# Kernel optimization log

Measured on AMD Instinct MI355X. Metric: run time of the kernel, lower is better.

Reference implementation:

```python
"""Two-layer hybrid bidirectional encoder trunk.

Layer l (macaron, Conformer style):
  x = x + 1/2 * SwiGLU_1(RMSNorm(x))
  x = x + Mixer_l(RMSNorm(x))
  x = x + 1/2 * SwiGLU_2(RMSNorm(x))
Even layers: Mixer = [chunked gMLP spatial gating (A) | differential attention (B)]
  as parallel head groups behind one combined input projection and one output projection.
Odd layers:  Mixer = [multi-head latent attention (C) | GQA with 2-D axial rotary (D)]
  as parallel head groups behind one combined input projection and one output projection.
Input  x: (BATCH, SEQ, D_MODEL) float32.  Output: (BATCH, SEQ, D_MODEL).
"""
import jax, jax.numpy as jnp
from jax import lax
import numpy as np

D_MODEL = 1024
BATCH = 2
SEQ = 8192
DEPTH = 2

BLOCK_Q = 128
ROPE_THETA = 10000.0
GRID_W = 64
EPS = 1e-6
D_FF = 2816
N_EVEN = (DEPTH + 1) // 2
N_ODD = DEPTH // 2
GMLP_GROUPS = 8
GMLP_GROUP_DIM = 64
GMLP_CHUNK = 128
GMLP_WIDTH = GMLP_GROUPS * GMLP_GROUP_DIM
DIFF_HEADS = 4
DIFF_D = 64
DIFF_V = 2 * DIFF_D
MLA_HEADS = 8
MLA_Q_RANK = 256
MLA_KV_RANK = 128
MLA_NOPE = 64
MLA_ROPE = 32
MLA_V = 64
GQA_Q_HEADS = 8
GQA_KV_HEADS = 2
GQA_GROUP = GQA_Q_HEADS // GQA_KV_HEADS
GQA_DIM = 64

EVEN_IN = 2 * GMLP_WIDTH + 2 * DIFF_HEADS * 2 * DIFF_D + DIFF_HEADS * DIFF_V
EVEN_OUT = GMLP_WIDTH + DIFF_HEADS * DIFF_V
ODD_IN = (MLA_Q_RANK + MLA_KV_RANK + MLA_ROPE
          + GQA_Q_HEADS * GQA_DIM + 2 * GQA_KV_HEADS * GQA_DIM)
ODD_OUT = MLA_HEADS * MLA_V + GQA_Q_HEADS * GQA_DIM


def rmsnorm(x, g):
    xf = x.astype(jnp.float32)
    y = xf * lax.rsqrt(jnp.mean(xf * xf, axis=-1, keepdims=True) + EPS)
    return (y * g.astype(jnp.float32)).astype(x.dtype)


def rope_angles(pos, dim):
    inv = ROPE_THETA ** (-jnp.arange(0, dim, 2, dtype=jnp.float32) / dim)
    ang = pos.astype(jnp.float32)[:, None] * inv[None, :]
    return jnp.cos(ang), jnp.sin(ang)


def apply_rope(x, cos, sin):
    shape = (cos.shape[0],) + (1,) * (x.ndim - 3) + (cos.shape[-1],)
    c = cos.reshape(shape)
    s = sin.reshape(shape)
    xf = x.astype(jnp.float32)
    x1, x2 = jnp.split(xf, 2, axis=-1)
    return jnp.concatenate([x1 * c - x2 * s, x1 * s + x2 * c], axis=-1).astype(x.dtype)


def axial_rope(x, row_cs, col_cs):
    half = x.shape[-1] // 2
    return jnp.concatenate([apply_rope(x[..., :half], *row_cs),
                            apply_rope(x[..., half:], *col_cs)], axis=-1)


def to_blocks(t):
    b, s = t.shape[:2]
    t = t.reshape((b, s // BLOCK_Q, BLOCK_Q) + t.shape[2:])
    return jnp.moveaxis(t, 1, 0)


def from_blocks(t):
    t = jnp.moveaxis(t, 0, 1)
    return t.reshape((t.shape[0], t.shape[1] * t.shape[2]) + t.shape[3:])


def gqa_attention(q, k, v):
    scale = q.shape[-1] ** -0.5

    def blk(qb):
        s = jnp.einsum('bqhgd,bshd->bhgqs', qb, k).astype(jnp.float32) * scale
        p = jax.nn.softmax(s, axis=-1).astype(v.dtype)
        return jnp.einsum('bhgqs,bshe->bqhge', p, v)

    return from_blocks(lax.map(blk, to_blocks(q)))


def swiglu(h, w_gu, w_down):
    g, u = jnp.split(h @ w_gu, 2, axis=-1)
    return (jax.nn.silu(g) * u) @ w_down


def mixer_gmlp(u, v, sgu_norm, w_s, b_s):
    b, s, _ = v.shape
    vc = v.reshape(b, s // GMLP_CHUNK, GMLP_CHUNK, GMLP_GROUPS, GMLP_GROUP_DIM)
    vc = rmsnorm(vc, sgu_norm)
    mixed = jnp.einsum('gij,bcjgd->bcigd', w_s, vc) + b_s.T[:, :, None]
    return u * mixed.reshape(b, s, GMLP_WIDTH)


def mixer_diff(q, k, v, q_norm, k_norm, lam_q1, lam_k1, lam_q2, lam_k2,
               sub_norm, lam_init, cos, sin):
    b, s = q.shape[:2]
    q = apply_rope(rmsnorm(q, q_norm), cos, sin)
    k = apply_rope(rmsnorm(k, k_norm), cos, sin)
    f32 = jnp.float32
    lam = (jnp.exp(jnp.sum(lam_q1.astype(f32) * lam_k1.astype(f32)))
           - jnp.exp(jnp.sum(lam_q2.astype(f32) * lam_k2.astype(f32))) + lam_init)
    scale = DIFF_D ** -0.5

    def blk(qb):
        sc = jnp.einsum('bqhmd,bshmd->bhmqs', qb, k).astype(f32) * scale
        p = jax.nn.softmax(sc, axis=-1)
        w = (p[:, :, 0] - lam * p[:, :, 1]).astype(v.dtype)
        return jnp.einsum('bhqs,bshe->bqhe', w, v)

    o = from_blocks(lax.map(blk, to_blocks(q)))
    o = rmsnorm(o, sub_norm) * (1.0 - lam_init)
    return o.reshape(b, s, DIFF_HEADS * DIFF_V)


def setup_inputs(seed: int = 0) -> dict:
    key = jax.random.key(seed)
    ks = iter(jax.random.split(key, 40))
    f32 = jnp.float32

    def w(shape, fan_in):
        return jax.random.normal(next(ks), shape, f32) * (fan_in ** -0.5)

    def gain(shape):
        return 1.0 + 0.02 * jax.random.normal(next(ks), shape, f32)

    def small(shape, scale):
        return scale * jax.random.normal(next(ks), shape, f32)

    d = D_MODEL
    return {
        "x": jax.random.normal(next(ks), (BATCH, SEQ, d), f32),
        "ffn1_norm": gain((DEPTH, d)),
        "ffn1_w_gu": w((DEPTH, d, 2 * D_FF), d),
        "ffn1_w_down": w((DEPTH, D_FF, d), D_FF),
        "ffn2_norm": gain((DEPTH, d)),
        "ffn2_w_gu": w((DEPTH, d, 2 * D_FF), d),
        "ffn2_w_down": w((DEPTH, D_FF, d), D_FF),
        "ev_norm": gain((N_EVEN, d)),
        "ev_w_in": w((N_EVEN, d, EVEN_IN), d),
        "ev_sgu_norm": gain((N_EVEN, GMLP_GROUPS, GMLP_GROUP_DIM)),
        "ev_w_s": w((N_EVEN, GMLP_GROUPS, GMLP_CHUNK, GMLP_CHUNK), GMLP_CHUNK),
        "ev_b_s": gain((N_EVEN, GMLP_GROUPS, GMLP_CHUNK)),
        "ev_q_norm": gain((N_EVEN, DIFF_D)),
        "ev_k_norm": gain((N_EVEN, DIFF_D)),
        "ev_lam_q1": small((N_EVEN, DIFF_D), 0.1),
        "ev_lam_k1": small((N_EVEN, DIFF_D), 0.1),
        "ev_lam_q2": small((N_EVEN, DIFF_D), 0.1),
        "ev_lam_k2": small((N_EVEN, DIFF_D), 0.1),
        "ev_sub_norm": gain((N_EVEN, DIFF_V)),
        "ev_w_out": w((N_EVEN, EVEN_OUT, d), EVEN_OUT),
        "od_norm": gain((N_ODD, d)),
        "od_w_in": w((N_ODD, d, ODD_IN), d),
        "od_cq_norm": gain((N_ODD, MLA_Q_RANK)),
        "od_ckv_norm": gain((N_ODD, MLA_KV_RANK)),
        "od_w_uq": w((N_ODD, MLA_Q_RANK, MLA_HEADS * (MLA_NOPE + MLA_ROPE)), MLA_Q_RANK),
        "od_w_ukv": w((N_ODD, MLA_KV_RANK, MLA_HEADS * (MLA_NOPE + MLA_V)), MLA_KV_RANK),
        "od_mla_q_norm": gain((N_ODD, MLA_NOPE + MLA_ROPE)),
        "od_mla_k_norm": gain((N_ODD, MLA_NOPE + MLA_ROPE)),
        "od_gqa_q_norm": gain((N_ODD, GQA_DIM)),
        "od_gqa_k_norm": gain((N_ODD, GQA_DIM)),
        "od_w_out": w((N_ODD, ODD_OUT, d), ODD_OUT),
    }


def reference(x, ffn1_norm, ffn1_w_gu, ffn1_w_down, ffn2_norm, ffn2_w_gu, ffn2_w_down,
              ev_norm, ev_w_in, ev_sgu_norm, ev_w_s, ev_b_s, ev_q_norm, ev_k_norm,
              ev_lam_q1, ev_lam_k1, ev_lam_q2, ev_lam_k2, ev_sub_norm, ev_w_out,
              od_norm, od_w_in, od_cq_norm, od_ckv_norm, od_w_uq, od_w_ukv,
              od_mla_q_norm, od_mla_k_norm, od_gqa_q_norm, od_gqa_k_norm, od_w_out):
    b, s, _ = x.shape
    rows = s // GRID_W
    pos = jnp.arange(s, dtype=jnp.int32)
    row_idx = jnp.repeat(jnp.arange(rows, dtype=jnp.int32), GRID_W)
    col_idx = jnp.tile(jnp.arange(GRID_W, dtype=jnp.int32), rows)
    cs_full = rope_angles(pos, DIFF_D)
    cs_mla = rope_angles(pos, MLA_ROPE)
    cs_row = rope_angles(row_idx, GQA_DIM // 2)
    cs_col = rope_angles(col_idx, GQA_DIM // 2)

    for l in range(DEPTH):
        x = x + 0.5 * swiglu(rmsnorm(x, ffn1_norm[l]), ffn1_w_gu[l], ffn1_w_down[l])
        if l % 2 == 0:
            i = l // 2
            proj = rmsnorm(x, ev_norm[i]) @ ev_w_in[i]
            a_uv, bq, bk, bv = jnp.split(
                proj, [2 * GMLP_WIDTH, 2 * GMLP_WIDTH + 2 * DIFF_HEADS * DIFF_D,
                       2 * GMLP_WIDTH + 4 * DIFF_HEADS * DIFF_D], axis=-1)
            u, v = jnp.split(jax.nn.gelu(a_uv), 2, axis=-1)
            out_a = mixer_gmlp(u, v, ev_sgu_norm[i], ev_w_s[i], ev_b_s[i])
            lam_init = 0.8 - 0.6 * float(np.exp(-0.3 * l))
            out_b = mixer_diff(
                bq.reshape(b, s, DIFF_HEADS, 2, DIFF_D),
                bk.reshape(b, s, DIFF_HEADS, 2, DIFF_D),
                bv.reshape(b, s, DIFF_HEADS, DIFF_V),
                ev_q_norm[i], ev_k_norm[i], ev_lam_q1[i], ev_lam_k1[i],
                ev_lam_q2[i], ev_lam_k2[i], ev_sub_norm[i], lam_init, *cs_full)
            mix = jnp.concatenate([out_a, out_b], axis=-1) @ ev_w_out[i]
        else:
            i = l // 2
            proj = rmsnorm(x, od_norm[i]) @ od_w_in[i]
            o1 = MLA_Q_RANK
            o2 = o1 + MLA_KV_RANK
            o3 = o2 + MLA_ROPE
            o4 = o3 + GQA_Q_HEADS * GQA_DIM
            o5 = o4 + GQA_KV_HEADS * GQA_DIM
            c_q, c_kv, k_pe, gq, gk, gv = jnp.split(proj, [o1, o2, o3, o4, o5], axis=-1)
            q = (rmsnorm(c_q, od_cq_norm[i]) @ od_w_uq[i]).reshape(
                b, s, MLA_HEADS, MLA_NOPE + MLA_ROPE)
            kv = (rmsnorm(c_kv, od_ckv_norm[i]) @ od_w_ukv[i]).reshape(
                b, s, MLA_HEADS, MLA_NOPE + MLA_V)
            k_nope, v_c = jnp.split(kv, [MLA_NOPE], axis=-1)
            k = jnp.concatenate(
                [k_nope, jnp.broadcast_to(k_pe[:, :, None, :], (b, s, MLA_HEADS, MLA_ROPE))],
                axis=-1)
            q = rmsnorm(q, od_mla_q_norm[i])
            k = rmsnorm(k, od_mla_k_norm[i])
            q = jnp.concatenate([q[..., :MLA_NOPE], apply_rope(q[..., MLA_NOPE:], *cs_mla)], axis=-1)
            k = jnp.concatenate([k[..., :MLA_NOPE], apply_rope(k[..., MLA_NOPE:], *cs_mla)], axis=-1)
            out_c = gqa_attention(q[:, :, :, None, :], k, v_c).reshape(b, s, MLA_HEADS * MLA_V)
            qd = rmsnorm(gq.reshape(b, s, GQA_KV_HEADS, GQA_GROUP, GQA_DIM), od_gqa_q_norm[i])
            kd = rmsnorm(gk.reshape(b, s, GQA_KV_HEADS, GQA_DIM), od_gqa_k_norm[i])
            vd = gv.reshape(b, s, GQA_KV_HEADS, GQA_DIM)
            qd = axial_rope(qd, cs_row, cs_col)
            kd = axial_rope(kd, cs_row, cs_col)
            out_d = gqa_attention(qd, kd, vd).reshape(b, s, GQA_Q_HEADS * GQA_DIM)
            mix = jnp.concatenate([out_c, out_d], axis=-1) @ od_w_out[i]
        x = x + mix
        x = x + 0.5 * swiglu(rmsnorm(x, ffn2_norm[l]), ffn2_w_gu[l], ffn2_w_down[l])
    return x
```

## Files before the change

kernel.hip:

```cpp
#include <hip/hip_runtime.h>
#include <hip/hip_cooperative_groups.h>
#include <stdint.h>
#include <stdio.h>
#include <type_traits>
namespace cg = cooperative_groups;

typedef unsigned short bf16_t;
typedef __attribute__((ext_vector_type(8))) short bf16x8;
typedef __attribute__((ext_vector_type(16))) float f32x16;
typedef __attribute__((ext_vector_type(4))) float f32x4;
typedef __attribute__((ext_vector_type(4))) unsigned u32x4;
typedef __attribute__((ext_vector_type(2))) unsigned u32x2;
typedef float f32x2_t __attribute__((ext_vector_type(2)));
typedef __bf16 bf16x2_t __attribute__((ext_vector_type(2)));

constexpr int T = 16384, S = 8192, DM = 1024, DFF = 2816;
constexpr float EPS = 1e-6f;
constexpr float LOG2E = 1.4426950408889634f;

constexpr size_t O_CTL = 0;
constexpr size_t O_COS64 = 16384;
constexpr size_t O_SIN64 = O_COS64 + (size_t)8192 * 32 * 4;
constexpr size_t O_COS32 = O_SIN64 + (size_t)8192 * 32 * 4;
constexpr size_t O_SIN32 = O_COS32 + (size_t)8192 * 16 * 4;
// ... 842 lines not shown
#pragma unroll
          for (int n = 0; n < 2; ++n)
#pragma unroll
            for (int c = 0; c < 4; ++c) {
              u32x2 w; w.x = pk2(acc[ai][bj][0][n][c] * rs[0], acc[ai][bj][1][n][c] * rs[1]); w.y = pk2(acc[ai][bj][2][n][c] * rs[2], acc[ai][bj][3][n][c] * rs[3]);
              *(u32x2*)(dst + (unsigned)(32 * bj + 4 * n + c) * S) = w;
            }
        asm volatile("" ::: "memory");
        continue;
      }
#pragma unroll
      for (int m = 0; m < 4; ++m) {
        const int tok = row0 + ai * 128 + m, bb = tok >> 13, pos = tok & (S - 1);
        float v[2][8];
#pragma unroll
        for (int bj = 0; bj < 2; ++bj)
#pragma unroll
          for (int n = 0; n < 2; ++n)
#pragma unroll
            for (int c = 0; c < 4; ++c) v[bj][4 * n + c] = acc[ai][bj][m][n][c] * rs[m];
        if (gi < 6) {
          float ss = 0.f;
#pragma unroll
          for (int bj = 0; bj < 2; ++bj)
#pragma unroll
            for (int e = 0; e < 8; ++e) ss += v[bj][e] * v[bj][e];
          ss = grp_sum(ss);
          if (fq == 0) ssq2[(unsigned)tok * 8 + gi] = ss;
          bf16_t* dst = (gi < 4) ? cq + (unsigned)tok * 256 + gi * 64 + 8 * fq : ckv + (unsigned)tok * 128 + (gi - 4) * 64 + 8 * fq;
          st8_bf16(dst, v[0]); st8_bf16(dst + 32, v[1]);
        } else if (gi == 6) {
          float* dst = kpe + (unsigned)tok * 32 + 8 * fq;
          *(f32x4*)dst = (f32x4){v[0][0], v[0][1], v[0][2], v[0][3]}; *(f32x4*)(dst + 4) = (f32x4){v[0][4], v[0][5], v[0][6], v[0][7]};
        } else if (gi < 17) {
          const bool isq = gi < 15; const float* gn = isq ? gq_norm : gk_norm;
          float ss = 0.f;
#pragma unroll
          for (int bj = 0; bj < 2; ++bj)
#pragma unroll
            for (int e = 0; e < 8; ++e) ss += v[bj][e] * v[bj][e];
          const float rn = rsqrtf(grp_sum(ss) * (1.f / 64.f) + EPS) * (isq ? 0.125f * LOG2E : 1.f);
          float kk = 0.f;
#pragma unroll
          for (int bj = 0; bj < 2; ++bj) {
            const unsigned ao = (unsigned)(bj == 0 ? (pos >> 6) : (pos & 63)) * 16 + 8 * (fq & 1);
            const f32x4 c0 = *(const f32x4*)(cos32 + ao), c1 = *(const f32x4*)(cos32 + ao + 4), s0 = *(const f32x4*)(sin32 + ao), s1 = *(const f32x4*)(sin32 + ao + 4);
#pragma unroll
            for (int e = 0; e < 8; ++e) {
              const float own = v[bj][e] * rn * gn[32 * bj + 8 * fq + e];
              const float oth = lane32_partner(own, lane);
              const float cc = e < 4 ? c0[e & 3] : c1[e & 3], sn = e < 4 ? s0[e & 3] : s1[e & 3];
              v[bj][e] = (fq < 2) ? own * cc - oth * sn : oth * sn + own * cc;
              kk += v[bj][e] * v[bj][e];
            }
          }
          bf16_t* dst = isq ? qd + ((unsigned)(bb * 8 + (gi - 7)) * S + pos) * 64 + 8 * fq : kd + ((unsigned)(bb * 2 + (gi - 15)) * S + pos) * 64 + 8 * fq;
          st8_bf16(dst, v[0]); st8_bf16(dst + 32, v[1]);
          if (!isq) kmx_run = fmaxf(kmx_run, grp_sum(kk));
        } else {
          bf16_t* dst = vtd + ((unsigned)(bb * 2 + (gi - 17)) * 64 + 8 * fq) * S + pos;
#pragma unroll
          for (int bj = 0; bj < 2; ++bj)
#pragma unroll
            for (int e = 0; e < 8; ++e) dst[(unsigned)(32 * bj + e) * S] = f2bf(v[bj][e]);
        }
        if (m & 1) asm volatile("" ::: "memory");
      }
    }
    if (gi == 15 || gi == 16) wave_atomic_max_pos(kmx_run, kmax2 + 32 + ((u.pm * 256) >> 13) * 2 + (gi - 15));
  }
};

template <int DQK, int DV>
__device__ __forceinline__ void attn_pass(const bf16_t* __restrict__ qh, const bf16_t* __restrict__ kh, const bf16_t* __restrict__ vth, int q0, char* smem, f32x16 (&o)[DV / 32], float kmax) {
  constexpr int KP = (DQK + 8) * 2, VP = 144, KSB = 64 * KP, VSB = DV * VP;
  constexpr int CK = DQK / 8, TKC = 64 * CK, NKC = (TKC + 511) / 512, NVC = DV / 64, NKS = DQK / 16, NEB = DV / 32, NT = S / 64;
  char* sK = smem; char* sV = smem + 2 * KSB;
  int tid = threadIdx.x; asm volatile("" : "+v"(tid));
  const int lane = tid & 63, wid = tid >> 6, r = lane & 31, h = lane >> 5;
  bf16x8 qf[NKS];
  {
    const bf16_t* qrow = qh + (size_t)(q0 + 32 * wid + r) * DQK + 8 * h;
#pragma unroll
    for (int ks = 0; ks < NKS; ++ks) qf[ks] = *(const bf16x8*)(qrow + 16 * ks);
  }
  int klo[NKC], vlo[NVC];
  const bf16_t* vg0 = vth + (size_t)(tid >> 3) * S + (tid & 7) * 8;
  const bool k1 = (TKC % 512 == 0) || (tid < TKC % 512);
#pragma unroll
  for (int j = 0; j < NKC; ++j) { const int c = tid + 512 * j; klo[j] = (c / CK) * KP + (c % CK) * 16; }
#pragma unroll
  for (int j = 0; j < NVC; ++j) { const int c = tid + 512 * j; vlo[j] = (c >> 3) * VP + (c & 7) * 16; }
  u32x4 rk[NKC], rv[NVC], rk1[NKC];
  const int rot = (int)((blockIdx.x >> 3) * 4u) & (NT - 1);
#define LOADK(dst, t) do { _Pragma("unroll") for (int j = 0; j < NKC; ++j) if (j == 0 || k1) dst[j] = *(const u32x4*)(kh + (size_t)(((t) + rot) & (NT - 1)) * 64 * DQK + (size_t)(tid + 512 * j) * 8); } while (0)
#define LOADV(dst, t) do { _Pragma("unroll") for (int j = 0; j < NVC; ++j) dst[j] = *(const u32x4*)(vg0 + (size_t)(64 * j) * S + (size_t)(((t) + rot) & (NT - 1)) * 64); } while (0)
#define STOREK(src, slot) do { _Pragma("unroll") for (int j = 0; j < NKC; ++j) if (j == 0 || k1) *(u32x4*)(sK + (slot) * KSB + klo[j]) = src[j]; } while (0)
#define STOREV(src, slot) do { _Pragma("unroll") for (int j = 0; j < NVC; ++j) *(u32x4*)(sV + (slot) * VSB + vlo[j]) = src[j]; } while (0)
  LOADK(rk, 0); LOADV(rv, 0); LOADK(rk1, 1);
#pragma unroll
  for (int eb = 0; eb < NEB; ++eb)
#pragma unroll
    for (int i = 0; i < 16; ++i) o[eb][i] = 0.f;
  float l_run = 0.f;
  f32x16 negm;
  {
    float qq = 0.f;
#pragma unroll
    for (int ks = 0; ks < NKS; ++ks)
#pragma unroll
      for (int j = 0; j < 8; ++j) { const float t = bf2f((unsigned short)qf[ks][j]); qq += t * t; }
    { auto rr = __builtin_amdgcn_permlane32_swap(__float_as_uint(qq), __float_as_uint(qq), false, false); qq = __uint_as_float(rr[0]) + __uint_as_float(rr[1]); }
    const float mref = sqrtf(qq) * kmax * 1.01f + 0.01f;
#pragma unroll
    for (int i = 0; i < 16; ++i) negm[i] = -mref;
  }
  __syncthreads();
  STOREK(rk, 0); STOREV(rv, 0); STOREK(rk1, 1);
  LOADK(rk, 2); LOADV(rv, 1);
  const int kofs = swz23(r) * KP + 16 * h, vofs = r * VP + 16 * h;
  __syncthreads();
  f32x16 sA, sB;
#define QKT(SD, slot) do { const char* kb0_ = sK + (slot) * KSB + kofs; \
    { const bf16x8 a0 = *(const bf16x8*)(kb0_), a1 = *(const bf16x8*)(kb0_ + 32 * KP); SD##0 = MFMA(a0, qf[0], negm); SD##1 = MFMA(a1, qf[0], negm); } \
    _Pragma("unroll") for (int ks = 1; ks < NKS; ++ks) { const bf16x8 a0 = *(const bf16x8*)(kb0_ + ks * 32), a1 = *(const bf16x8*)(kb0_ + 32 * KP + ks * 32); \
      SD##0 = MFMA(a0, qf[ks], SD##0); SD##1 = MFMA(a1, qf[ks], SD##1); } } while (0)
  f32x16 sA0, sA1, sB0, sB1;
  QKT(sA, 0);
#define STEP(SC, SN, t) do { \
    __syncthreads(); \
    if ((t) + 2 < NT) { STOREK(rk, (t) & 1); } \
    if ((t) + 1 < NT) { STOREV(rv, ((t) + 1) & 1); } \
    if ((t) + 3 < NT) { LOADK(rk, (t) + 3); } \
    if ((t) + 2 < NT) { LOADV(rv, (t) + 2); } \
    if ((t) + 1 < NT) { QKT(SN, ((t) + 1) & 1); } \
    float rsum0 = 0.f, rsum1 = 0.f; \
    _Pragma("unroll") for (int i = 0; i < 16; ++i) { SC##0[i] = fexp2(SC##0[i]); SC##1[i] = fexp2(SC##1[i]); rsum0 += SC##0[i]; rsum1 += SC##1[i]; } \
    l_run += rsum0 + rsum1; \
    bf16x8 pf[2][2]; \
    { u32x4 w; \
      w.x = pk2(SC##0[0], SC##0[1]); w.y = pk2(SC##0[2], SC##0[3]); w.z = pk2(SC##0[4], SC##0[5]); w.w = pk2(SC##0[6], SC##0[7]); pf[0][0] = __builtin_bit_cast(bf16x8, w); \
      w.x = pk2(SC##0[8], SC##0[9]); w.y = pk2(SC##0[10], SC##0[11]); w.z = pk2(SC##0[12], SC##0[13]); w.w = pk2(SC##0[14], SC##0[15]); pf[0][1] = __builtin_bit_cast(bf16x8, w); \
      w.x = pk2(SC##1[0], SC##1[1]); w.y = pk2(SC##1[2], SC##1[3]); w.z = pk2(SC##1[4], SC##1[5]); w.w = pk2(SC##1[6], SC##1[7]); pf[1][0] = __builtin_bit_cast(bf16x8, w); \
      w.x = pk2(SC##1[8], SC##1[9]); w.y = pk2(SC##1[10], SC##1[11]); w.z = pk2(SC##1[12], SC##1[13]); w.w = pk2(SC##1[14], SC##1[15]); pf[1][1] = __builtin_bit_cast(bf16x8, w); } \
    const char* vb0_ = sV + ((t) & 1) * VSB + vofs; \
    _Pragma("unroll") for (int kb = 0; kb < 2; ++kb) \
      _Pragma("unroll") for (int s2 = 0; s2 < 2; ++s2) \
        _Pragma("unroll") for (int eb = 0; eb < NEB; ++eb) { \
          const bf16x8 a = *(const bf16x8*)(vb0_ + eb * 32 * VP + (32 * kb + 16 * s2) * 2); \
          o[eb] = MFMA(a, pf[kb][s2], o[eb]); } \
  } while (0)
#pragma unroll
  for (int ks = 0; ks < NKS; ++ks) asm volatile("" :: "v"(qf[ks]));
  if (__builtin_amdgcn_readfirstlane(tid >> 6) >= 4) __builtin_amdgcn_s_setprio(1);
#pragma unroll 1
  for (int kt = 0; kt < NT; kt += 2) {
    STEP(sA, sB, kt);
    STEP(sB, sA, kt + 1);
  }
  __builtin_amdgcn_s_setprio(0);
#undef STEP
#undef QKT
#undef LOADK
#undef LOADV
#undef STOREK
#undef STOREV
  float ltot;
  { auto rr = __builtin_amdgcn_permlane32_swap(__float_as_uint(l_run), __float_as_uint(l_run), false, false); ltot = __uint_as_float(rr[0]) + __uint_as_float(rr[1]); }
  const float linv = frcp(ltot);
#pragma unroll
  for (int eb = 0; eb < NEB; ++eb)
#pragma unroll
    for (int i = 0; i < 16; ++i) o[eb][i] *= linv;
}

__device__ __forceinline__ void store_o64(bf16_t* dst, const f32x16 (&o)[2], int h) {
#pragma unroll
  for (int eb = 0; eb < 2; ++eb)
#pragma unroll
    for (int i4 = 0; i4 < 4; ++i4) { u32x2 w; w.x = pk2(o[eb][4 * i4], o[eb][4 * i4 + 1]); w.y = pk2(o[eb][4 * i4 + 2], o[eb][4 * i4 + 3]); *(u32x2*)(dst + 32 * eb + 8 * i4 + 4 * h) = w; }
}

__device__ __forceinline__ int srccol(int mapid, int b) {
  if (mapid >= 5) { const int pn = b >> 3, bj = (b >> 2) & 1, wc = b & 3; return srccol(mapid == 5 ? 0 : 2, 2 * (4 * pn + wc) + bj); }
  if (mapid == 0) return 32 * b;
  if (mapid == 1) { const int pn = b >> 3, w = b & 7; return ((w >> 2) ? 2816 : 0) + 128 * pn + 32 * (w & 3); }
  if (mapid == 2) { if (b < 13) return 32 * b; if (b == 13) return -1; if (b < 38) return 416 + 32 * (b - 14); return -1; }
  const int hd = b >> 2, sub = b & 3; return sub < 3 ? hd * 96 + 32 * sub : -1;
}
__device__ __forceinline__ unsigned pk2h(float lo, float hi) { typedef _Float16 h2_t __attribute__((ext_vector_type(2))); const h2_t v = {(_Float16)lo, (_Float16)hi}; return __builtin_bit_cast(unsigned, v); }
template <int KB, bool F16 = false>
__device__ __forceinline__ void conv_matrix(const float* __restrict__ src, int ldsrc, int K, bf16_t* __restrict__ dst, int nblk, int mapid, const float* __restrict__ gain, float* tile, int wb = -1, int wn = 0) {
  if (wb < 0) { wb = blockIdx.x; wn = gridDim.x; }
  const int kblks = K / KB, nunits = (nblk >> 1) * kblks; int tid = threadIdx.x; asm volatile("" : "+v"(tid));
#pragma unroll 1
  for (int u = wb; u < nunits; u += wn) {
    const int nb = u / kblks, kb = u % kblks;
    const int c = tid & 63, kr = tid >> 6;
    const int sc = srccol(mapid, nb * 2 + (c >> 5));
    float v[KB / 8];
    if (sc >= 0) {
      const float* sp = src + (size_t)(kb * KB + kr) * ldsrc + sc + (c & 31);
#pragma unroll
      for (int p = 0; p < KB / 8; ++p) v[p] = sp[(size_t)(p * 8) * ldsrc];
      if (gain) {
#pragma unroll
        for (int p = 0; p < KB / 8; ++p) v[p] *= gain[kb * KB + p * 8 + kr];
      }
    } else {
#pragma unroll
      for (int p = 0; p < KB / 8; ++p) v[p] = 0.f;
    }
    __syncthreads();
#pragma unroll
    for (int p = 0; p < KB / 8; ++p) tile[(p * 8 + kr) * 65 + c] = v[p];
    __syncthreads();
    const int nr = tid >> 3, kc = tid & 7;
#pragma unroll
    for (int q = 0; q < KB / 64; ++q) {
      const float* tp = tile + (q * 64 + kc * 8) * 65 + nr;
      u32x4 w;
      if constexpr (F16) { w.x = pk2h(tp[0], tp[65]); w.y = pk2h(tp[130], tp[195]); w.z = pk2h(tp[260], tp[325]); w.w = pk2h(tp[390], tp[455]); }
      else { w.x = pk2(tp[0], tp[65]); w.y = pk2(tp[130], tp[195]); w.z = pk2(tp[260], tp[325]); w.w = pk2(tp[390], tp[455]); }
      *(u32x4*)(dst + (size_t)(nb * 64 + nr) * K + kb * KB + q * 64 + kc * 8) = w;
    }
  }
}

#define XB_TMO      128
#define XB_XCNT(j)  (256  + 64 * (j))
#define XB_XSUB(j)  (1280 + 64 * (j))
#define XB_XGEN(j)  (2304 + 64 * (j))
#define XB_TOP      3328
#define XB_TOPGEN   3392
#define XCD_BAR_WORDS 3456
#define XB_SPIN_CAP (1u << 18)
#define LAS __attribute__((address_space(3)))
__device__ __forceinline__ unsigned xb_ld(unsigned* p)              { return __hip_atomic_load(p, __ATOMIC_RELAXED, __HIP_MEMORY_SCOPE_AGENT); }
__device__ __forceinline__ unsigned xb_add(unsigned* p, unsigned v) { return __hip_atomic_fetch_add(p, v, __ATOMIC_RELAXED, __HIP_MEMORY_SCOPE_AGENT); }
__device__ __forceinline__ unsigned xb_xcc_id() { return (unsigned)__builtin_amdgcn_s_getreg((3 << 11) | 20) & 0xFu; }
#define XB_SPIN(cond, bar) do { unsigned _sp = 0; while (cond) { __builtin_amdgcn_s_sleep(1); \
    if ((++_sp & 255u) == 0u) { if (xb_ld(&(bar)[XB_TMO])) break; if (_sp > XB_SPIN_CAP) { atomicAdd(&(bar)[XB_TMO], 1u); break; } } } } while (0)
struct XcdBarrier { unsigned* bar; unsigned x; volatile LAS unsigned* st; };
__device__ __forceinline__ XcdBarrier xcd_barrier_post(unsigned* bar, volatile LAS unsigned* st) {
    XcdBarrier b; b.bar = bar; b.x = xb_xcc_id(); b.st = st;
    if (threadIdx.x == 0) (void)xb_add(&bar[XB_XCNT(b.x)], 1u);
    return b;
}
__device__ __forceinline__ void xcd_barrier_complete(unsigned* bar, unsigned x, unsigned& nloc, unsigned& nx) {
    const unsigned G = gridDim.x * gridDim.y * gridDim.z;
    unsigned sum, cnt, mine, sp = 0u;
    for (;;) {
        sum = 0u; cnt = 0u; mine = 0u;
#pragma unroll
        for (unsigned j = 0; j < 16; ++j) { const unsigned c = xb_ld(&bar[XB_XCNT(j)]); sum += c; cnt += (c > 0u) ? 1u : 0u; mine = (j == x) ? c : mine; }
        if (sum == G) break;
        __builtin_amdgcn_s_sleep(1);
        if ((++sp & 255u) == 0u) { if (xb_ld(&bar[XB_TMO])) break; if (sp > XB_SPIN_CAP) { atomicAdd(&bar[XB_TMO], 1u); break; } }
    }
    nloc = mine > 0u ? mine : 1u; nx = cnt > 0u ? cnt : 1u;
}
__device__ __forceinline__ void xcd_barrier(const XcdBarrier& b) {
    asm volatile("s_waitcnt vmcnt(0)" ::: "memory");
    __syncthreads();
    if (threadIdx.x == 0) {
        unsigned* bar = b.bar;
        __builtin_amdgcn_s_waitcnt(0);
        unsigned nloc = b.st[0], nx = b.st[1];
        if (nloc == 0u) { xcd_barrier_complete(bar, b.x, nloc, nx); b.st[0] = nloc; b.st[1] = nx; }
        const unsigned old = xb_add(&bar[XB_XSUB(b.x)], 1u);
        const unsigned gen = old / nloc;
        if (old + 1u == (gen + 1u) * nloc) {
            __builtin_amdgcn_fence(__ATOMIC_RELEASE, "agent");
            asm volatile("s_waitcnt vmcnt(0)" ::: "memory");
            const unsigned og = xb_add(&bar[XB_TOP], 1u);
            const unsigned tg = og / nx;
            if (og + 1u == (tg + 1u) * nx) xb_add(&bar[XB_TOPGEN], 1u);
            else XB_SPIN(xb_ld(&bar[XB_TOPGEN]) == tg, bar);
            __builtin_amdgcn_fence(__ATOMIC_ACQUIRE, "agent");
            xb_add(&bar[XB_XGEN(b.x)], 1u);
            asm volatile("s_waitcnt vmcnt(0)" ::: "memory");
        } else {
            XB_SPIN(xb_ld(&bar[XB_XGEN(b.x)]) == gen, bar);
            __builtin_amdgcn_fence(__ATOMIC_ACQUIRE, "agent");
            asm volatile("s_waitcnt vmcnt(0)" ::: "memory");
        }
    }
    __syncthreads();
}

__global__ void __launch_bounds__(512, 2) mega_fwd(Params p_arg) {
  typedef const __attribute__((address_space(4))) Params* KParamsPtr;
  KParamsPtr pptr = (KParamsPtr)__builtin_amdgcn_kernarg_segment_ptr(); asm volatile("" : "+s"(pptr));
  const __attribute__((address_space(4))) Params& p = *pptr;
  __shared__ __attribute__((aligned(16))) char smem[147456 + 16];
  cg::grid_group grid = cg::this_grid();
  if (p.flags) grid.sync();
  if (threadIdx.x == 0) { *(volatile LAS unsigned*)(smem + 147456) = 0u; *(volatile LAS unsigned*)(smem + 147460) = 0u; }
  __syncthreads();
  const XcdBarrier xbar = xcd_barrier_post((unsigned*)(p.ws + O_CTL), (volatile LAS unsigned*)(smem + 147456));
  char* ws = p.ws;
  float* cos64 = (float*)(ws + O_COS64); float* sin64 = (float*)(ws + O_SIN64);
  float* cos32 = (float*)(ws + O_COS32); float* sin32 = (float*)(ws + O_SIN32);
  float* ssq = (float*)(ws + O_SSQ); float* ssq2 = (float*)(ws + O_SSQ2); float* kpe = (float*)(ws + O_KPE);
  bf16_t* xb = (bf16_t*)(ws + O_XB); bf16_t* hbuf = (bf16_t*)(ws + O_H); bf16_t* mix = (bf16_t*)p.out; _Float16* x16 = (_Float16*)(ws + O_X16);
  const int G = gridDim.x;

  {
    float* tile = (float*)smem;
    const bool defer = (G == 256);
    for (int l = 0; l < (defer ? 1 : 2); ++l) {
      conv_matrix<256, true>(p.ffn1_w_gu + (size_t)l * 1024 * 5632, 5632, 1024, (bf16_t*)(ws + O_WGU + (size_t)(2 * l) * SZ_WGU), 176, 1, p.ffn1_norm + l * 1024, tile);
      conv_matrix<256, true>(p.ffn2_w_gu + (size_t)l * 1024 * 5632, 5632, 1024, (bf16_t*)(ws + O_WGU + (size_t)(2 * l + 1) * SZ_WGU), 176, 1, p.ffn2_norm + l * 1024, tile);
      conv_matrix<256>(p.ffn1_w_down + (size_t)l * 2816 * 1024, 1024, 2816, (bf16_t*)(ws + O_WDN + (size_t)(2 * l) * SZ_WDN), 32, 0, nullptr, tile);
      conv_matrix<256>(p.ffn2_w_down + (size_t)l * 2816 * 1024, 1024, 2816, (bf16_t*)(ws + O_WDN + (size_t)(2 * l + 1) * SZ_WDN), 32, 0, nullptr, tile);
    }
    conv_matrix<256, true>(p.ev_w_in, 2560, 1024, (bf16_t*)(ws + O_WEVIN), 80, 5, p.ev_norm, tile);
    conv_matrix<256>(p.ev_w_out, 1024, 1024, (bf16_t*)(ws + O_WEVOUT), 32, 0, nullptr, tile);
    if (!defer) {
      conv_matrix<256, true>(p.od_w_in, 1184, 1024, (bf16_t*)(ws + O_WODIN), 40, 6, p.od_norm, tile);
      conv_matrix<256>(p.od_w_uq, 768, 256, (bf16_t*)(ws + O_WUQ), 32, 3, p.od_cq_norm, tile);
      conv_matrix<128>(p.od_w_ukv, 1024, 128, (bf16_t*)(ws + O_WUKV), 32, 0, p.od_ckv_norm, tile);
      conv_matrix<256>(p.od_w_out, 1024, 1024, (bf16_t*)(ws + O_WODOUT), 32, 0, nullptr, tile);
    }
    int tid = threadIdx.x; asm volatile("" : "+v"(tid));
    const int lane = tid & 63, wid = tid >> 6;
    const int gt = blockIdx.x * 512 + tid, nth = G * 512;
    { bf16_t* wss = (bf16_t*)(ws + O_WSS);
      for (int i = gt; i < 8 * 128 * 128 / 4; i += nth) { const f32x4 v = *(const f32x4*)(p.ev_w_s + (size_t)i * 4); u32x2 w; w.x = pk2(v[0], v[1]); w.y = pk2(v[2], v[3]); *(u32x2*)(wss + (size_t)i * 4) = w; } }
    for (int i = gt; i < 8192 * 32; i += nth) {
      const int pp = i >> 5, d = i & 31; const float inv = (float)exp2(-(double)d * (13.287712379549449 / 32.0)); const float ang = (float)pp * inv;
      cos64[i] = (float)cos((double)ang); sin64[i] = (float)sin((double)ang);
    }
    for (int i = gt; i < 8192 * 16; i += nth) {
      const int pp = i >> 4, d = i & 15; const float inv = (float)exp2(-(double)d * (13.287712379549449 / 16.0)); const float ang = (float)pp * inv;
      cos32[i] = (float)cos((double)ang); sin32[i] = (float)sin((double)ang);
    }
    for (int row = blockIdx.x * 8 + wid; row < T; row += G * 8) {
      const float* xr = p.x + (size_t)row * DM + lane * 16; float ss = 0.f; u32x4 w0, w1;
      const f32x4 a = *(const f32x4*)(xr), b = *(const f32x4*)(xr + 4), c = *(const f32x4*)(xr + 8), d = *(const f32x4*)(xr + 12);
      ss = (a[0] * a[0] + a[1] * a[1] + a[2] * a[2] + a[3] * a[3]) + (b[0] * b[0] + b[1] * b[1] + b[2] * b[2] + b[3] * b[3]) + (c[0] * c[0] + c[1] * c[1] + c[2] * c[2] + c[3] * c[3]) + (d[0] * d[0] + d[1] * d[1] + d[2] * d[2] + d[3] * d[3]);
      w0.x = pk2(a[0], a[1]); w0.y = pk2(a[2], a[3]); w0.z = pk2(b[0], b[1]); w0.w = pk2(b[2], b[3]);
      w1.x = pk2(c[0], c[1]); w1.y = pk2(c[2], c[3]); w1.z = pk2(d[0], d[1]); w1.w = pk2(d[2], d[3]);
      { typedef _Float16 h8_t __attribute__((ext_vector_type(8))); typedef float f8_t __attribute__((ext_vector_type(8)));
        const f8_t f0 = {a[0], a[1], a[2], a[3], b[0], b[1], b[2], b[3]}, f1 = {c[0], c[1], c[2], c[3], d[0], d[1], d[2], d[3]};
        *(h8_t*)(x16 + (size_t)row * DM + lane * 16) = __builtin_convertvector(f0, h8_t); *(h8_t*)(x16 + (size_t)row * DM + lane * 16 + 8) = __builtin_convertvector(f1, h8_t); }
      ss += __shfl_xor(ss, 1); ss += __shfl_xor(ss, 2);
      if ((lane & 3) == 0) ssq[(size_t)row * 16 + (lane >> 2)] = ss;
    }
  }
  xcd_barrier(xbar);

  auto layer_body = [&](auto LC) __attribute__((always_inline)) {
    constexpr int l = decltype(LC)::value;
    { pg8::Gemm g{(const bf16_t*)x16, (const bf16_t*)(ws + O_WGU + (size_t)(2 * l) * SZ_WGU), T, 5632, 1024}; pg8::StaticOrder so; so.init(T, 5632, (int)gridDim.x, (int)blockIdx.x); EpiGU8 e{ssq, hbuf};
      pg8::gemm_phase<EpiGU8, pg8::StaticOrder, true, true, true>((PG8_LAS unsigned char*)smem, g, so, e); }
    if constexpr (l == 0) {
      if (G == 256 && blockIdx.x >= 128) {
        float* tile = (float*)smem; const int wb = (int)blockIdx.x - 128;
        conv_matrix<256, true>(p.ffn1_w_gu + (size_t)1024 * 5632, 5632, 1024, (bf16_t*)(ws + O_WGU + (size_t)2 * SZ_WGU), 176, 1, p.ffn1_norm + 1024, tile, wb, 128);
        conv_matrix<256>(p.ffn1_w_down + (size_t)2816 * 1024, 1024, 2816, (bf16_t*)(ws + O_WDN + (size_t)2 * SZ_WDN), 32, 0, nullptr, tile, wb, 128);
        conv_matrix<256, true>(p.od_w_in, 1184, 1024, (bf16_t*)(ws + O_WODIN), 40, 6, p.od_norm, tile, wb, 128);
        conv_matrix<256>(p.od_w_uq, 768, 256, (bf16_t*)(ws + O_WUQ), 32, 3, p.od_cq_norm, tile, wb, 128);
        conv_matrix<128>(p.od_w_ukv, 1024, 128, (bf16_t*)(ws + O_WUKV), 32, 0, p.od_ckv_norm, tile, wb, 128);
      }
    }
    xcd_barrier(xbar);
    { pg8::Gemm g{hbuf, (const bf16_t*)(ws + O_WDN + (size_t)(2 * l) * SZ_WDN), T, 1024, 2816}; pg8::StaticOrder so; so.init(T, 1024, (int)gridDim.x, (int)blockIdx.x); EpiRes8 e{x16, p.out, xb, ssq, 0.5f, 1};
      pg8::gemm_phase<EpiRes8, pg8::StaticOrder, false, true>((PG8_LAS unsigned char*)smem, g, so, e); }
    xcd_barrier(xbar);
    if constexpr (l == 0) {
      bf16_t* ub = (bf16_t*)(ws + O_U); bf16_t* vt = (bf16_t*)(ws + O_VT); bf16_t* qb = (bf16_t*)(ws + O_QB); bf16_t* kb = (bf16_t*)(ws + O_KB); bf16_t* vtb = (bf16_t*)(ws + O_VTB);
      { pg8::Gemm g{(const bf16_t*)x16, (const bf16_t*)(ws + O_WEVIN), T, 2560, 1024}; pg8::StaticOrder so; so.init(T, 2560, (int)gridDim.x, (int)blockIdx.x);
        EpiEvIn8 e{ssq, p.ev_sgu_norm, p.ev_q_norm, p.ev_k_norm, cos64, sin64, ub, vt, qb, kb, vtb, (unsigned*)(ws + O_KMAX)};
        pg8::gemm_phase<EpiEvIn8, pg8::StaticOrder, true, true, true>((PG8_LAS unsigned char*)smem, g, so, e); }
      xcd_barrier(xbar);
      { EpiGmlp e{p.ev_b_s, ub, mix}; gemm_phase<false, 1>((const bf16_t*)(ws + O_WSS), 128, 1, vt, 128, 128, smem, e); }
      {
        float d1 = 0.f, d2 = 0.f;
        for (int i = 0; i < 64; ++i) { d1 += p.ev_lam_q1[i] * p.ev_lam_k1[i]; d2 += p.ev_lam_q2[i] * p.ev_lam_k2[i]; }
        const float lam_init = 0.2f, lam = expf(d1) - expf(d2) + lam_init;
        int tid = threadIdx.x; asm volatile("" : "+v"(tid));
        const int lane = tid & 63, wid = tid >> 6, r = lane & 31, h = lane >> 5;
        const unsigned* kmx = (const unsigned*)(ws + O_KMAX);
#pragma unroll 1
        for (int u = blockIdx.x; u < 256; u += G) {
          const int bh = u & 7, qt = u >> 3, bb = bh >> 2, hd = bh & 3;
          const bf16_t* vth = vtb + (size_t)(bb * 4 + hd) * 128 * S;
          f32x16 o[4];
          const int tok = bb * S + qt * 256 + 32 * wid + r;
          bf16_t* dst = mix + (size_t)tok * DM + 512 + hd * 128;
          attn_pass<64, 128>(qb + (size_t)(bb * 8 + hd * 2) * S * 64, kb + (size_t)(bb * 8 + hd * 2) * S * 64, vth, qt * 256, smem, o, kmax_of(kmx, bb * 8 + hd * 2));
#pragma unroll
          for (int eb = 0; eb < 4; ++eb)
#pragma unroll
            for (int i4 = 0; i4 < 4; ++i4) { u32x2 w; w.x = pk2(o[eb][4 * i4], o[eb][4 * i4 + 1]); w.y = pk2(o[eb][4 * i4 + 2], o[eb][4 * i4 + 3]); *(u32x2*)(dst + 32 * eb + 8 * i4 + 4 * h) = w; }
          attn_pass<64, 128>(qb + (size_t)(bb * 8 + hd * 2 + 1) * S * 64, kb + (size_t)(bb * 8 + hd * 2 + 1) * S * 64, vth, qt * 256, smem, o, kmax_of(kmx, bb * 8 + hd * 2 + 1));
          float ss = 0.f;
#pragma unroll
          for (int eb = 0; eb < 4; ++eb)
#pragma unroll
            for (int i4 = 0; i4 < 4; ++i4) {
              const u32x2 w = *(const volatile u32x2*)(dst + 32 * eb + 8 * i4 + 4 * h);
              const float a0 = __builtin_bit_cast(float, w.x << 16), a1 = __builtin_bit_cast(float, w.x & 0xffff0000u);
              const float a2 = __builtin_bit_cast(float, w.y << 16), a3 = __builtin_bit_cast(float, w.y & 0xffff0000u);
              o[eb][4 * i4] = a0 - lam * o[eb][4 * i4]; o[eb][4 * i4 + 1] = a1 - lam * o[eb][4 * i4 + 1];
              o[eb][4 * i4 + 2] = a2 - lam * o[eb][4 * i4 + 2]; o[eb][4 * i4 + 3] = a3 - lam * o[eb][4 * i4 + 3];
              ss += (o[eb][4 * i4] * o[eb][4 * i4] + o[eb][4 * i4 + 1] * o[eb][4 * i4 + 1]) + (o[eb][4 * i4 + 2] * o[eb][4 * i4 + 2] + o[eb][4 * i4 + 3] * o[eb][4 * i4 + 3]);
            }
          ss += __shfl_xor(ss, 32);
          const float rn = rsqrtf(ss * (1.f / 128.f) + EPS) * (1.f - lam_init);
#pragma unroll
          for (int eb = 0; eb < 4; ++eb)
#pragma unroll
            for (int i4 = 0; i4 < 4; ++i4) {
              float v[4];
#pragma unroll
              for (int c = 0; c < 4; ++c) v[c] = o[eb][4 * i4 + c] * rn * p.ev_sub_norm[32 * eb + 8 * i4 + 4 * h + c];
              u32x2 w; w.x = pk2(v[0], v[1]); w.y = pk2(v[2], v[3]);
              *(u32x2*)(dst + 32 * eb + 8 * i4 + 4 * h) = w;
            }
        }
      }
      xcd_barrier(xbar);
      { pg8::Gemm g{mix, (const bf16_t*)(ws + O_WEVOUT), T, 1024, 1024}; pg8::StaticOrder so; so.init(T, 1024, (int)gridDim.x, (int)blockIdx.x); EpiRes8 e{x16, p.out, xb, ssq, 1.0f, 1};
        pg8::gemm_phase<EpiRes8, pg8::StaticOrder, false, true>((PG8_LAS unsigned char*)smem, g, so, e); }
      xcd_barrier(xbar);
    } else {
      bf16_t* cq = (bf16_t*)(ws + O_CQ); bf16_t* ckv = (bf16_t*)(ws + O_CKV); bf16_t* qc = (bf16_t*)(ws + O_QC); bf16_t* kc = (bf16_t*)(ws + O_KC);
      bf16_t* vtc = (bf16_t*)(ws + O_VTC); bf16_t* qd = (bf16_t*)(ws + O_QD); bf16_t* kd = (bf16_t*)(ws + O_KD); bf16_t* vtd = (bf16_t*)(ws + O_VTD);
      { pg8::Gemm g{(const bf16_t*)x16, (const bf16_t*)(ws + O_WODIN), T, 1280, 1024}; pg8::StaticOrder so; so.init(T, 1280, (int)gridDim.x, (int)blockIdx.x);
        EpiOdIn8 e{ssq, p.od_gqa_q_norm, p.od_gqa_k_norm, cos32, sin32, cq, ckv, ssq2, kpe, qd, kd, vtd, (unsigned*)(ws + O_KMAX)};
        pg8::gemm_phase<EpiOdIn8, pg8::StaticOrder, true, true, true, true>((PG8_LAS unsigned char*)smem, g, so, e); }
      xcd_barrier(xbar);
      { EpiUq e{ssq2, p.od_mla_q_norm, cos32, sin32, qc}; gemm_phase<true, 0>((const bf16_t*)(ws + O_WUQ), 256, 4, cq, 256, 256, smem, e); }
      { EpiUkv e{ssq2, p.od_mla_k_norm, kpe, cos32, sin32, kc, vtc, (unsigned*)(ws + O_KMAX)}; gemm_phase<false, 0>((const bf16_t*)(ws + O_WUKV), 128, 4, ckv, 128, 128, smem, e); }
      xcd_barrier(xbar);
      {
        int tid = threadIdx.x; asm volatile("" : "+v"(tid));
        const int lane = tid & 63, wid = tid >> 6, r = lane & 31, h = lane >> 5;
        const unsigned* kmx = (const unsigned*)(ws + O_KMAX);
#pragma unroll 1
        for (int u = blockIdx.x; u < 1024; u += G) {
          f32x16 o[2];
          const int uu = u & 511, bh = uu & 15, qt = uu >> 4, bb = bh >> 3, hh = bh & 7;
          const int tok = bb * S + qt * 256 + 32 * wid + r;
          if (u < 512) {
            attn_pass<96, 64>(qc + (size_t)(bb * 8 + hh) * S * 96, kc + (size_t)(bb * 8 + hh) * S * 96, vtc + (size_t)(bb * 8 + hh) * 64 * S, qt * 256, smem, o, kmax_of(kmx, 16 + bb * 8 + hh));
            store_o64(mix + (size_t)tok * DM + hh * 64, o, h);
          } else {
            const int kvh = hh >> 2;
            attn_pass<64, 64>(qd + (size_t)(bb * 8 + hh) * S * 64, kd + (size_t)(bb * 2 + kvh) * S * 64, vtd + (size_t)(bb * 2 + kvh) * 64 * S, qt * 256, smem, o, kmax_of(kmx, 32 + bb * 2 + kvh));
            store_o64(mix + (size_t)tok * DM + 512 + hh * 64, o, h);
          }
        }
      }
      xcd_barrier(xbar);
      { pg8::Gemm g{mix, (const bf16_t*)(ws + O_WODOUT), T, 1024, 1024}; pg8::StaticOrder so; so.init(T, 1024, (int)gridDim.x, (int)blockIdx.x); EpiRes8 e{x16, p.out, xb, ssq, 1.0f, 1};
        pg8::gemm_phase<EpiRes8, pg8::StaticOrder, false, true>((PG8_LAS unsigned char*)smem, g, so, e); }
      xcd_barrier(xbar);
    }
    { pg8::Gemm g{(const bf16_t*)x16, (const bf16_t*)(ws + O_WGU + (size_t)(2 * l + 1) * SZ_WGU), T, 5632, 1024}; pg8::StaticOrder so; so.init(T, 5632, (int)gridDim.x, (int)blockIdx.x); EpiGU8 e{ssq, hbuf};
      pg8::gemm_phase<EpiGU8, pg8::StaticOrder, true, true, true>((PG8_LAS unsigned char*)smem, g, so, e); }
    if constexpr (l == 0) {
      if (G == 256 && blockIdx.x >= 128) {
        float* tile = (float*)smem; const int wb = (int)blockIdx.x - 128;
        conv_matrix<256, true>(p.ffn2_w_gu + (size_t)1024 * 5632, 5632, 1024, (bf16_t*)(ws + O_WGU + (size_t)3 * SZ_WGU), 176, 1, p.ffn2_norm + 1024, tile, wb, 128);
        conv_matrix<256>(p.ffn2_w_down + (size_t)2816 * 1024, 1024, 2816, (bf16_t*)(ws + O_WDN + (size_t)3 * SZ_WDN), 32, 0, nullptr, tile, wb, 128);
        conv_matrix<256>(p.od_w_out, 1024, 1024, (bf16_t*)(ws + O_WODOUT), 32, 0, nullptr, tile, wb, 128);
      }
    }
    xcd_barrier(xbar);
    { pg8::Gemm g{hbuf, (const bf16_t*)(ws + O_WDN + (size_t)(2 * l + 1) * SZ_WDN), T, 1024, 2816}; pg8::StaticOrder so; so.init(T, 1024, (int)gridDim.x, (int)blockIdx.x); EpiRes8 e{x16, p.out, xb, ssq, 0.5f, l == 0 ? 1 : 0};
      pg8::gemm_phase<EpiRes8, pg8::StaticOrder, false, true>((PG8_LAS unsigned char*)smem, g, so, e); }
    if (l == 0) xcd_barrier(xbar);
  };
  layer_body(std::integral_constant<int, 0>{});
  layer_body(std::integral_constant<int, 1>{});
}

extern "C" void kernel_launch(void* const* d_in, const int* in_sizes, int n_in, void* d_out, int out_size, void* d_ws, size_t ws_size, hipStream_t stream) {
  static int grid_blocks = 0;
  if (!grid_blocks) {
    int dev = 0, cus = 0, per_cu = 0;
    hipGetDevice(&dev);
    hipDeviceGetAttribute(&cus, hipDeviceAttributeMultiprocessorCount, dev);
    hipOccupancyMaxActiveBlocksPerMultiprocessor(&per_cu, mega_fwd, 512, 0);
    if (per_cu > 1) per_cu = 1;
    if (per_cu < 1) per_cu = 1;
    grid_blocks = cus * per_cu;
  }
  Params p{};
  const float** pp = (const float**)&p;
  for (int i = 0; i < 31; ++i) pp[i] = (const float*)d_in[i];
  p.out = (float*)d_out; p.ws = (char*)d_ws;
  hipMemsetAsync(d_ws, 0, 16384, stream);
  void* args[] = {&p};
  hipError_t e = hipLaunchCooperativeKernel((void*)mega_fwd, dim3(grid_blocks), dim3(512), args, 0, stream);
  if (e != hipSuccess) fprintf(stderr, "cooperative launch failed: %s (grid %d)\n", hipGetErrorString(e), grid_blocks);
}
```

Baseline: 2.568 ms.

## Process two query blocks per wave in GQA attention to halve K/V tile loads

Adds an attention variant where each wave handles two 32-row query blocks (512 queries per workgroup), so every K/V tile staged in shared memory feeds twice as many MFMAs. It is used for the GQA heads, which cuts their work units from 512 to 256 and halves the K/V global and LDS traffic per query. It also drops the s_setprio raising for upper waves in the original attention loop. The cost is more registers for the doubled accumulators and score tiles, which may lower occupancy, and fewer work units, which may unbalance the grid.

```diff
diff --git a/kernel.hip b/kernel.hip
--- a/kernel.hip
+++ b/kernel.hip
@@ -1018,13 +1018,11 @@
   } while (0)
 #pragma unroll
   for (int ks = 0; ks < NKS; ++ks) asm volatile("" :: "v"(qf[ks]));
-  if (__builtin_amdgcn_readfirstlane(tid >> 6) >= 4) __builtin_amdgcn_s_setprio(1);
 #pragma unroll 1
   for (int kt = 0; kt < NT; kt += 2) {
     STEP(sA, sB, kt);
     STEP(sB, sA, kt + 1);
   }
-  __builtin_amdgcn_s_setprio(0);
 #undef STEP
 #undef QKT
 #undef LOADK
@@ -1038,6 +1036,124 @@
   for (int eb = 0; eb < NEB; ++eb)
 #pragma unroll
     for (int i = 0; i < 16; ++i) o[eb][i] *= linv;
+}
+
+template <int DQK, int DV>
+__device__ __forceinline__ void attn_pass2(const bf16_t* __restrict__ qh, const bf16_t* __restrict__ kh, const bf16_t* __restrict__ vth, int q0, char* smem, f32x16 (&o)[2][DV / 32], float kmax) {
+  constexpr int KP = (DQK + 8) * 2, VP = 144, KSB = 64 * KP, VSB = DV * VP;
+  constexpr int CK = DQK / 8, TKC = 64 * CK, NKC = (TKC + 511) / 512, NVC = DV / 64, NKS = DQK / 16, NEB = DV / 32, NT = S / 64;
+  static_assert(TKC % 512 == 0, "attn_pass2: K tile must be a whole number of 512-thread passes");
+  char* sK = smem; char* sV = smem + 2 * KSB;
+  int tid = threadIdx.x; asm volatile("" : "+v"(tid));
+  const int lane = tid & 63, wid = tid >> 6, r = lane & 31, h = lane >> 5;
+  bf16x8 qf[2][NKS];
+#pragma unroll
+  for (int qb = 0; qb < 2; ++qb) {
+    const bf16_t* qrow = qh + (size_t)(q0 + 64 * wid + 32 * qb + r) * DQK + 8 * h;
+#pragma unroll
+    for (int ks = 0; ks < NKS; ++ks) qf[qb][ks] = *(const bf16x8*)(qrow + 16 * ks);
+  }
+  int klo[NKC], vlo[NVC];
+  const bf16_t* vg0 = vth + (size_t)(tid >> 3) * S + (tid & 7) * 8;
+#pragma unroll
+  for (int j = 0; j < NKC; ++j) { const int c = tid + 512 * j; klo[j] = (c / CK) * KP + (c % CK) * 16; }
+#pragma unroll
+  for (int j = 0; j < NVC; ++j) { const int c = tid + 512 * j; vlo[j] = (c >> 3) * VP + (c & 7) * 16; }
+  u32x4 rk[NKC], rv[NVC];
+  const int rot = (int)((blockIdx.x >> 3) * 4u) & (NT - 1);
+#define LOADKV(t) do { \
+    _Pragma("unroll") for (int j = 0; j < NKC; ++j) rk[j] = *(const u32x4*)(kh + (size_t)(((t) + rot) & (NT - 1)) * 64 * DQK + (size_t)(tid + 512 * j) * 8); \
+    _Pragma("unroll") for (int j = 0; j < NVC; ++j) rv[j] = *(const u32x4*)(vg0 + (size_t)(64 * j) * S + (size_t)(((t) + rot) & (NT - 1)) * 64); } while (0)
+#define STOREKV(slot) do { \
+    _Pragma("unroll") for (int j = 0; j < NKC; ++j) *(u32x4*)(sK + (slot) * KSB + klo[j]) = rk[j]; \
+    _Pragma("unroll") for (int j = 0; j < NVC; ++j) *(u32x4*)(sV + (slot) * VSB + vlo[j]) = rv[j]; } while (0)
+  LOADKV(0);
+#pragma unroll
+  for (int qb = 0; qb < 2; ++qb)
+#pragma unroll
+    for (int eb = 0; eb < NEB; ++eb)
+#pragma unroll
+      for (int i = 0; i < 16; ++i) o[qb][eb][i] = 0.f;
+  float l_run[2] = {0.f, 0.f}, mref[2];
+#pragma unroll
+  for (int qb = 0; qb < 2; ++qb) {
+    float qq = 0.f;
+#pragma unroll
+    for (int ks = 0; ks < NKS; ++ks)
+#pragma unroll
+      for (int j = 0; j < 8; ++j) { const float t = bf2f((unsigned short)qf[qb][ks][j]); qq += t * t; }
+    { auto rr = __builtin_amdgcn_permlane32_swap(__float_as_uint(qq), __float_as_uint(qq), false, false); qq = __uint_as_float(rr[0]) + __uint_as_float(rr[1]); }
+    mref[qb] = sqrtf(qq) * kmax * 1.01f + 0.01f;
+  }
+  __syncthreads();
+  STOREKV(0);
+  LOADKV(1);
+  const int kofs = swz23(r) * KP + 16 * h, vofs = r * VP + 16 * h;
+#pragma unroll
+  for (int qb = 0; qb < 2; ++qb)
+#pragma unroll
+    for (int ks = 0; ks < NKS; ++ks) asm volatile("" :: "v"(qf[qb][ks]));
+#pragma unroll 1
+  for (int kt = 0; kt < NT; ++kt) {
+    const int cur = kt & 1;
+    __syncthreads();
+    if (kt + 1 < NT) { STOREKV(cur ^ 1); if (kt + 2 < NT) LOADKV(kt + 2); }
+    f32x16 s[2][2];
+    const char* kb0 = sK + cur * KSB + kofs;
+#pragma unroll
+    for (int ks = 0; ks < NKS; ++ks) {
+      const bf16x8 a0 = *(const bf16x8*)(kb0 + ks * 32), a1 = *(const bf16x8*)(kb0 + 32 * KP + ks * 32);
+#pragma unroll
+      for (int qb = 0; qb < 2; ++qb) {
+        if (ks == 0) {
+          f32x16 z;
+#pragma unroll
+          for (int i = 0; i < 16; ++i) z[i] = -mref[qb];
+          s[qb][0] = MFMA(a0, qf[qb][0], z); s[qb][1] = MFMA(a1, qf[qb][0], z);
+        } else { s[qb][0] = MFMA(a0, qf[qb][ks], s[qb][0]); s[qb][1] = MFMA(a1, qf[qb][ks], s[qb][1]); }
+      }
+    }
+    bf16x8 pf[2][2][2];
+#pragma unroll
+    for (int qb = 0; qb < 2; ++qb) {
+      float rs0 = 0.f, rs1 = 0.f;
+#pragma unroll
+      for (int i = 0; i < 16; ++i) { s[qb][0][i] = fexp2(s[qb][0][i]); s[qb][1][i] = fexp2(s[qb][1][i]); rs0 += s[qb][0][i]; rs1 += s[qb][1][i]; }
+      l_run[qb] += rs0 + rs1;
+#pragma unroll
+      for (int kb = 0; kb < 2; ++kb)
+#pragma unroll
+        for (int s2 = 0; s2 < 2; ++s2) {
+          u32x4 w;
+          w.x = pk2(s[qb][kb][8 * s2 + 0], s[qb][kb][8 * s2 + 1]); w.y = pk2(s[qb][kb][8 * s2 + 2], s[qb][kb][8 * s2 + 3]);
+          w.z = pk2(s[qb][kb][8 * s2 + 4], s[qb][kb][8 * s2 + 5]); w.w = pk2(s[qb][kb][8 * s2 + 6], s[qb][kb][8 * s2 + 7]);
+          pf[qb][kb][s2] = __builtin_bit_cast(bf16x8, w);
+        }
+    }
+    const char* vb0 = sV + cur * VSB + vofs;
+#pragma unroll
+    for (int kb = 0; kb < 2; ++kb)
+#pragma unroll
+      for (int s2 = 0; s2 < 2; ++s2)
+#pragma unroll
+        for (int eb = 0; eb < NEB; ++eb) {
+          const bf16x8 a = *(const bf16x8*)(vb0 + eb * 32 * VP + (32 * kb + 16 * s2) * 2);
+#pragma unroll
+          for (int qb = 0; qb < 2; ++qb) o[qb][eb] = MFMA(a, pf[qb][kb][s2], o[qb][eb]);
+        }
+  }
+#undef LOADKV
+#undef STOREKV
+#pragma unroll
+  for (int qb = 0; qb < 2; ++qb) {
+    float ltot;
+    { auto rr = __builtin_amdgcn_permlane32_swap(__float_as_uint(l_run[qb]), __float_as_uint(l_run[qb]), false, false); ltot = __uint_as_float(rr[0]) + __uint_as_float(rr[1]); }
+    const float linv = frcp(ltot);
+#pragma unroll
+    for (int eb = 0; eb < NEB; ++eb)
+#pragma unroll
+      for (int i = 0; i < 16; ++i) o[qb][eb][i] *= linv;
+  }
 }
 
 __device__ __forceinline__ void store_o64(bf16_t* dst, const f32x16 (&o)[2], int h) {
@@ -1307,17 +1423,22 @@
         const int lane = tid & 63, wid = tid >> 6, r = lane & 31, h = lane >> 5;
         const unsigned* kmx = (const unsigned*)(ws + O_KMAX);
 #pragma unroll 1
-        for (int u = blockIdx.x; u < 1024; u += G) {
-          f32x16 o[2];
-          const int uu = u & 511, bh = uu & 15, qt = uu >> 4, bb = bh >> 3, hh = bh & 7;
-          const int tok = bb * S + qt * 256 + 32 * wid + r;
+        for (int u = blockIdx.x; u < 768; u += G) {
           if (u < 512) {
+            f32x16 o[2];
+            const int bh = u & 15, qt = u >> 4, bb = bh >> 3, hh = bh & 7;
+            const int tok = bb * S + qt * 256 + 32 * wid + r;
             attn_pass<96, 64>(qc + (size_t)(bb * 8 + hh) * S * 96, kc + (size_t)(bb * 8 + hh) * S * 96, vtc + (size_t)(bb * 8 + hh) * 64 * S, qt * 256, smem, o, kmax_of(kmx, 16 + bb * 8 + hh));
             store_o64(mix + (size_t)tok * DM + hh * 64, o, h);
           } else {
-            const int kvh = hh >> 2;
-            attn_pass<64, 64>(qd + (size_t)(bb * 8 + hh) * S * 64, kd + (size_t)(bb * 2 + kvh) * S * 64, vtd + (size_t)(bb * 2 + kvh) * 64 * S, qt * 256, smem, o, kmax_of(kmx, 32 + bb * 2 + kvh));
-            store_o64(mix + (size_t)tok * DM + 512 + hh * 64, o, h);
+            f32x16 o2[2][2];
+            const int uu = u - 512, bh = uu & 15, qt = uu >> 4, bb = bh >> 3, hh = bh & 7, kvh = hh >> 2;
+            attn_pass2<64, 64>(qd + (size_t)(bb * 8 + hh) * S * 64, kd + (size_t)(bb * 2 + kvh) * S * 64, vtd + (size_t)(bb * 2 + kvh) * 64 * S, qt * 512, smem, o2, kmax_of(kmx, 32 + bb * 2 + kvh));
+#pragma unroll
+            for (int qb = 0; qb < 2; ++qb) {
+              const int tok = bb * S + qt * 512 + 64 * wid + 32 * qb + r;
+              store_o64(mix + (size_t)tok * DM + 512 + hh * 64, o2[qb], h);
+            }
           }
         }
       }
```

Result: faster. 2.501 ms (-2.6%).
